# Performance work log

Measured on AMD Instinct MI355X. Metric: run time of the kernel, lower is better.

## Reference

```python
"""One post-norm DeepNorm hybrid decoder layer with parallel head groups.

The mixing width is split into two head groups that read the same input x:
  group A: causal sliding-window (128) grouped-query attention with learned
           per-head attention sinks, computed in banded 128-query blocks;
  group B: DSA-style sparse attention. A lightweight indexer scores every
           causal key, I[t,s] = sum_h w[t,h] * relu(q_idx[t,h] . k_idx[s]).
           Each query keeps the top min(256, L/4) keys, gathers them and
           attends to them with shared-key/value (MQA) attention.
Each group's output is multiplied by a SiLU gate path of the group's width.
The gated outputs are concatenated and passed through one output projection.
The layer output is LayerNorm(alpha * x + y).

Inputs:
  x          (BATCH, SEQ, D_MODEL) float32
  positions  (BATCH, SEQ) int32
  per-layer parameters, each stacked over DEPTH.
Output:      (BATCH, SEQ, D_MODEL)
"""
import jax, jax.numpy as jnp
from jax import lax
import numpy as np

D_MODEL = 1024
BATCH = 2
SEQ = 8192
DEPTH = 1

HEAD_DIM = 64
D_MIX = D_MODEL
SWA_WIDTH = D_MIX // 2
SWA_Q_HEADS = SWA_WIDTH // HEAD_DIM
SWA_KV_HEADS = 2
SWA_GROUP = SWA_Q_HEADS // SWA_KV_HEADS
DSA_WIDTH = D_MIX - SWA_WIDTH
DSA_Q_HEADS = DSA_WIDTH // HEAD_DIM
IDX_HEADS = 4
IDX_DIM = 64
WINDOW = 128
BLOCK = 128
TOPK_MAX = 256
ROPE_THETA = 10000.0
LN_EPS = 1e-5
ALPHA = (2.0 * DEPTH) ** 0.25
BETA = (8.0 * DEPTH) ** -0.25
COLUMN_SIZES = (
    SWA_Q_HEADS * HEAD_DIM,
    SWA_KV_HEADS * HEAD_DIM,
    SWA_KV_HEADS * HEAD_DIM,
    SWA_WIDTH,
    DSA_Q_HEADS * HEAD_DIM,
    HEAD_DIM,
    HEAD_DIM,
    DSA_WIDTH,
    IDX_HEADS * IDX_DIM,
    IDX_DIM,
    IDX_HEADS,
)
VALUE_COLUMNS = (2, 6)
N_COLS = sum(COLUMN_SIZES)


def rope(x, pos):
    d = x.shape[-1]
    inv = ROPE_THETA ** (-jnp.arange(0, d, 2, dtype=jnp.float32) / d)
    ang = pos.astype(jnp.float32)[:, :, None, None] * inv
    cos, sin = jnp.cos(ang), jnp.sin(ang)
    x1, x2 = jnp.split(x.astype(jnp.float32), 2, axis=-1)
    return jnp.concatenate([x1 * cos - x2 * sin, x2 * cos + x1 * sin], axis=-1).astype(x.dtype)


def layer_norm(x, g, b):
    xf = x.astype(jnp.float32)
    mu = jnp.mean(xf, axis=-1, keepdims=True)
    var = jnp.mean(jnp.square(xf - mu), axis=-1, keepdims=True)
    y = (xf - mu) * lax.rsqrt(var + LN_EPS) * g.astype(jnp.float32) + b.astype(jnp.float32)
    return y.astype(x.dtype)


def sliding_window_sink_attention(q, k, v, sinks):
    b, s, _, d = q.shape
    nb = s // BLOCK
    qb = q.reshape(b, nb, BLOCK, SWA_KV_HEADS, SWA_GROUP, d)

    def with_prev(t):
        t = t.reshape(b, nb, BLOCK, SWA_KV_HEADS, d)
        prev = jnp.pad(t[:, :-1], ((0, 0), (1, 0), (0, 0), (0, 0), (0, 0)))
        return jnp.concatenate([prev, t], axis=2)

    kk, vv = with_prev(k), with_prev(v)
    logits = jnp.einsum('bnqgrd,bnkgd->bngrqk', qb, kk).astype(jnp.float32) * (d ** -0.5)
    blk = jnp.arange(nb)[:, None, None]
    qpos = blk * BLOCK + jnp.arange(BLOCK)[None, :, None]
    kpos = (blk - 1) * BLOCK + jnp.arange(2 * BLOCK)[None, None, :]
    rel = qpos - kpos
    mask = (rel >= 0) & (rel < WINDOW) & (kpos >= 0)
    logits = jnp.where(mask[None, :, None, None], logits, -jnp.inf)
    sink = jnp.broadcast_to(
        sinks.astype(jnp.float32).reshape(SWA_KV_HEADS, SWA_GROUP)[None, None, :, :, None, None],
        logits.shape[:-1] + (1,))
    probs = jax.nn.softmax(jnp.concatenate([logits, sink], axis=-1), axis=-1)[..., :-1]
    out = jnp.einsum('bngrqk,bnkgd->bnqgrd', probs.astype(v.dtype), vv)
    return out.reshape(b, s, SWA_Q_HEADS * d)


def dsa_sparse_attention(q, k, v, q_idx, k_idx, w_idx):
    b, s, h, d = q.shape
    n_sel = min(TOPK_MAX, s // 4)
    nb = s // BLOCK
    key_pos = jnp.arange(s)

    def to_blocks(t):
        return jnp.moveaxis(t.reshape((b, nb, BLOCK) + t.shape[2:]), 1, 0)

    def one_block(args):
        qb, qib, wb, tpos = args
        rel = jax.nn.relu(jnp.einsum('bqhd,bsd->bqhs', qib, k_idx).astype(jnp.float32))
        score = jnp.einsum('bqhs,bqh->bqs', rel, wb.astype(jnp.float32))
        causal = key_pos[None, :] <= tpos[:, None]
        score = jnp.where(causal[None], score, -jnp.inf)
        _, idx = lax.top_k(score, n_sel)
        k_sel = jax.vmap(lambda kk, ii: kk[ii])(k, idx)
        v_sel = jax.vmap(lambda vv, ii: vv[ii])(v, idx)
        logits = jnp.einsum('bqhd,bqkd->bhqk', qb, k_sel).astype(jnp.float32) * (d ** -0.5)
        valid = idx <= tpos[None, :, None]
        logits = jnp.where(valid[:, None], logits, -jnp.inf)
        p = jax.nn.softmax(logits, axis=-1).astype(v.dtype)
        return jnp.einsum('bhqk,bqkd->bqhd', p, v_sel)

    qpos = jnp.arange(s).reshape(nb, BLOCK)
    out = lax.map(one_block, (to_blocks(q), to_blocks(q_idx), to_blocks(w_idx), qpos))
    return jnp.moveaxis(out, 0, 1).reshape(b, s, h * d)


def hybrid_layer(x, positions, w_in, b_in, sinks, w_out, b_out, ln_gain, ln_bias):
    b, s, _ = x.shape
    hcat = jnp.einsum('bsd,dc->bsc', x, w_in) + b_in
    splits = np.cumsum(COLUMN_SIZES)[:-1].tolist()
    aq, ak, av, ag, bq, bk, bv, bg, iq, ik, iw = jnp.split(hcat, splits, axis=-1)
    aq = rope(aq.reshape(b, s, SWA_Q_HEADS, HEAD_DIM), positions)
    ak = rope(ak.reshape(b, s, SWA_KV_HEADS, HEAD_DIM), positions)
    av = av.reshape(b, s, SWA_KV_HEADS, HEAD_DIM)
    a_out = sliding_window_sink_attention(aq, ak, av, sinks) * jax.nn.silu(ag)
    bq = rope(bq.reshape(b, s, DSA_Q_HEADS, HEAD_DIM), positions)
    bk = rope(bk.reshape(b, s, 1, HEAD_DIM), positions)[:, :, 0]
    iq = rope(iq.reshape(b, s, IDX_HEADS, IDX_DIM), positions)
    ik = rope(ik.reshape(b, s, 1, IDX_DIM), positions)[:, :, 0]
    iw = iw * (IDX_HEADS ** -0.5 * IDX_DIM ** -0.5)
    b_mix = dsa_sparse_attention(bq, bk, bv, iq, ik, iw) * jax.nn.silu(bg)
    y = jnp.einsum('bsc,cd->bsd', jnp.concatenate([a_out, b_mix], axis=-1), w_out) + b_out
    return layer_norm(ALPHA * x + y, ln_gain, ln_bias)


def setup_inputs(seed: int = 0) -> dict:
    key = jax.random.key(seed)
    ks = jax.random.split(key, 9)
    x = jax.random.normal(ks[0], (BATCH, SEQ, D_MODEL), jnp.float32)
    positions = jnp.broadcast_to(jnp.arange(SEQ, dtype=jnp.int32), (BATCH, SEQ))
    col_scale = jnp.concatenate([
        jnp.full((n,), BETA if i in VALUE_COLUMNS else 1.0, jnp.float32)
        for i, n in enumerate(COLUMN_SIZES)])
    w_in = jax.random.normal(ks[1], (DEPTH, D_MODEL, N_COLS), jnp.float32) * (D_MODEL ** -0.5) * col_scale
    b_in = 0.02 * jax.random.normal(ks[2], (DEPTH, N_COLS), jnp.float32)
    swa_sinks = jax.random.normal(ks[3], (DEPTH, SWA_Q_HEADS), jnp.float32)
    w_out = jax.random.normal(ks[4], (DEPTH, D_MIX, D_MODEL), jnp.float32) * (D_MIX ** -0.5) * BETA
    b_out = 0.02 * jax.random.normal(ks[5], (DEPTH, D_MODEL), jnp.float32)
    ln_gain = 1.0 + 0.02 * jax.random.normal(ks[6], (DEPTH, D_MODEL), jnp.float32)
    ln_bias = 0.02 * jax.random.normal(ks[7], (DEPTH, D_MODEL), jnp.float32)
    return {"x": x, "positions": positions, "w_in": w_in, "b_in": b_in,
            "swa_sinks": swa_sinks, "w_out": w_out, "b_out": b_out,
            "ln_gain": ln_gain, "ln_bias": ln_bias}


def reference(x, positions, w_in, b_in, swa_sinks, w_out, b_out, ln_gain, ln_bias):
    h = x
    for layer in range(DEPTH):
        h = hybrid_layer(h, positions, w_in[layer], b_in[layer], swa_sinks[layer],
                         w_out[layer], b_out[layer], ln_gain[layer], ln_bias[layer])
    return h
```

## Files before the change

kernel.hip:

```cpp
#include <hip/hip_runtime.h>
#include <hip/hip_cooperative_groups.h>
#include <cstdio>
#include <cstdint>
namespace cg = cooperative_groups;
namespace pg8 {
#define PG8_LAS __attribute__((address_space(3)))
typedef unsigned short bf16_t;
typedef short bf16x8 __attribute__((ext_vector_type(8)));
typedef float f32x4 __attribute__((ext_vector_type(4)));
typedef unsigned u32x4 __attribute__((ext_vector_type(4)));
constexpr int BM = 256, BK = 64, HALF = 128, HTB = HALF * BK * 2  , STAGE_BYTES = 8 * HTB, NXCD = 8, WGM = 8;

__host__ __device__ __forceinline__ int lds_byte(int r, int c) { const int st = (r >> 4) * 2 + (c >> 5), rr = r & 15, cc = c & 31, ob = rr * 64 + cc * 2; return st * 1024 + (ob ^ (((ob >> 9) & 1) << 5)); }
__host__ __device__ __forceinline__ void stage_rc(int b, int& R, int& C) { const int st = b / 1024, sb = b % 1024, swz = sb ^ (((sb >> 9) & 1) << 5); R = (st >> 1) * 16 + swz / 64; C = (st & 1) * 32 + (swz % 64) / 2; }
__host__ __device__ __forceinline__ int perm32(int rho) { const int n = rho >> 4, i = rho & 15; return 8 * (i >> 2) + 4 * n + (i & 3); }

struct Unit { int pm, pn; };
struct Gemm { const bf16_t* A; const bf16_t* Bt; int M, N, K; };

struct StaticOrder {
    int nM, nN, nwg, G, c;
    __host__ __device__ void init(int M, int N, int G_, int c_) { nM = M / BM; nN = N / BM; nwg = nM * nN; G = G_; c = c_; }
    __host__ __device__ bool next(int i, Unit& u) const {
        const long L = (long)i * G + c; if (L >= nwg) return false;
// ... 90 lines not shown
            PG8_LDB(B1, 1, 1); PG8_STAGE(PG8_SB(1, 0), b3, voffB);
            PG8_BAR; PG8_WAIT_L(0); PG8_MMA(0, 1, At, B1); PG8_BAR;
            PG8_LDA(At, 1, 1); PG8_STAGE(PG8_SA(1, 0), a3, voffA);
            PG8_BAR; PG8_WAIT_L(0); PG8_MMA(1, 0, At, B0); PG8_BAR; PG8_SCHED;
            PG8_STAGE(PG8_SB(1, 1), b3 + hstep, voffB);
            PG8_WAIT_V(6); PG8_BAR; PG8_MMA(1, 1, At, B1); PG8_BAR;
            }
        }
        if constexpr (ALIGN_EPI) { if (wr == 0) PG8_BAR; }
        if constexpr (!Epi::AFTER_DRAIN) { E(acc, cur, wr, wc, fr, fq); S.done(cur); }
        if (!has_next) break;
#pragma unroll
        for (int a = 0; a < 2; ++a)
#pragma unroll
            for (int b = 0; b < 2; ++b)
#pragma unroll
                for (int m = 0; m < 4; ++m)
#pragma unroll
                    for (int n = 0; n < 2; ++n) acc[a][b][m][n] = (f32x4){0.f, 0.f, 0.f, 0.f};
        cur = nxt; cA = nA; cB = nB; ++ui;
        if constexpr (ALIGN_EPI) { if (wr == 1) PG8_BAR; }
    }
    PG8_WAIT_V(0);
    if constexpr (!ALIGN_EPI) { if (wr == 0) PG8_BAR; }
    PG8_BAR;
    if constexpr (Epi::AFTER_DRAIN) { E.fused(acc, cur, wr, wc, fr, fq, lds, wid, lane); S.done(cur); }
#undef PG8_SA
#undef PG8_SB
#undef PG8_STAGE
#undef PG8_LDA
#undef PG8_LDB
#undef PG8_MMA
#undef PG8_WAIT_V
#undef PG8_WAIT_L
#undef PG8_BAR
#undef PG8_SCHED
}
}
#define LAS __attribute__((address_space(3)))
typedef unsigned short bf16_t;
typedef short bf16x8 __attribute__((ext_vector_type(8)));
typedef short s16x4 __attribute__((ext_vector_type(4)));
typedef float f32x4 __attribute__((ext_vector_type(4)));
typedef float f32x2 __attribute__((ext_vector_type(2)));
typedef float f32x16 __attribute__((ext_vector_type(16)));
typedef unsigned u32x4 __attribute__((ext_vector_type(4)));
typedef unsigned u32x2 __attribute__((ext_vector_type(2)));
using pg8::cvt_pk_bf16;

constexpr int SEQ = 8192, NB = 2, M = NB * SEQ, DM = 1024, NCOL = 2756, NPAD = 2816, HP = 2752;
constexpr int C_AQ = 0, C_AK = 512, C_AV = 640, C_AG = 768, C_BQ = 1280, C_BK = 1792, C_BV = 1856, C_BG = 1920, C_IQ = 2432, C_IK = 2688, C_IW = 2752;
constexpr float LOG2E = 1.4426950408889634f, QSCALE = 0.125f * LOG2E, LN_EPS = 1e-5f;
constexpr float ALPHA = 1.189207115002721f;
constexpr size_t MiB = 1u << 20;
constexpr size_t WS_CTL = 0, WS_BTIN = 2 * MiB, WS_BTOUT = 8 * MiB, WS_CS = 10 * MiB, WS_IW = 14 * MiB, WS_NSEL = 15 * MiB, WS_SEL = 16 * MiB,
                 WS_XN = 24 * MiB, WS_H = 56 * MiB, WS_MIX = 142 * MiB, WS_YPRE = 174 * MiB, WS_END = 238 * MiB;
constexpr int LDS_BYTES = 160768;
constexpr int NTHREADS = 512, NWAVES = 8;
#define MFMA32(a, b, c) __builtin_amdgcn_mfma_f32_32x32x16_bf16((a), (b), (c), 0, 0, 0)
#define LDSWAIT() asm volatile("s_waitcnt lgkmcnt(0)" ::: "memory")

__device__ __forceinline__ int crow(int i, int h) { return (i & 3) + 8 * (i >> 2) + 4 * h; }
__device__ __forceinline__ int swap45(int c) { return (c & ~48) | ((c & 16) << 1) | ((c & 32) >> 1); }
__device__ __forceinline__ float bf2f(unsigned short b) { return __uint_as_float((unsigned)b << 16); }
__device__ __forceinline__ bf16x8 ldg16(const bf16_t* p) { return *(const bf16x8*)p; }
__device__ __forceinline__ bf16x8 pack8(const f32x16& x, int s) {
  u32x4 p; p.x = cvt_pk_bf16(x[8 * s + 0], x[8 * s + 1]); p.y = cvt_pk_bf16(x[8 * s + 2], x[8 * s + 3]); p.z = cvt_pk_bf16(x[8 * s + 4], x[8 * s + 5]); p.w = cvt_pk_bf16(x[8 * s + 6], x[8 * s + 7]);
  return __builtin_bit_cast(bf16x8, p);
}
__device__ __forceinline__ float relu1(float x) { return __builtin_amdgcn_fmed3f(x, 0.f, __builtin_inff()); }
__device__ __forceinline__ s16x4 tr_read(LAS unsigned char* p) { return __builtin_amdgcn_ds_read_tr16_b64_v4i16((LAS s16x4*)p); }

struct Args { const float* x; const int* pos; const float* w_in; const float* b_in; const float* sinks; const float* w_out; const float* b_out; const float* ln_g; const float* ln_b;
              float* out; unsigned char* ws; };

__device__ __forceinline__ void p0_transpose_item(const float* W, int N, bf16_t* WT, bool perm, LAS float* scr, int item, int nblk, int lane) {
  const int kb = item / nblk, nb = item % nblk, k0 = 64 * kb, n0 = 32 * nb;
  const int nn = n0 + (lane & 31);
#pragma unroll 8
  for (int i = 0; i < 32; ++i) { const int kk = 2 * i + (lane >> 5); scr[kk * 33 + (lane & 31)] = nn < N ? W[(size_t)(k0 + kk) * N + nn] : 0.f; }
  LDSWAIT();
  const int c = lane & 7;
#pragma unroll
  for (int j = 0; j < 4; ++j) { const int n = (lane >> 3) + 8 * j; const LAS float* s = scr + (8 * c) * 33 + n;
    u32x4 o; o.x = cvt_pk_bf16(s[0 * 33], s[1 * 33]); o.y = cvt_pk_bf16(s[2 * 33], s[3 * 33]); o.z = cvt_pk_bf16(s[4 * 33], s[5 * 33]); o.w = cvt_pk_bf16(s[6 * 33], s[7 * 33]);
    const int grow = perm ? swap45(n0 + n) : (n0 + n);
    *(u32x4*)(WT + (size_t)grow * 1024 + k0 + 8 * c) = o; }
  LDSWAIT();
}
__device__ __forceinline__ void p0_prologue(const Args& a, LAS unsigned char* lds) {
  const int tid = threadIdx.x, lane = tid & 63, wid = tid >> 6;
  const int gw = blockIdx.x * NWAVES + wid, NGW = gridDim.x * NWAVES;
  LAS float* scr = (LAS float*)(lds + wid * 16384);
  bf16_t* BTIN = (bf16_t*)(a.ws + WS_BTIN); bf16_t* BTOUT = (bf16_t*)(a.ws + WS_BTOUT);
  constexpr int NBI = NPAD / 32, I_IN = 16 * NBI, I_OUT = 16 * 32;
  for (int it = gw; it < I_IN + I_OUT; it += NGW) {
    if (it < I_IN) p0_transpose_item(a.w_in, NCOL, BTIN, true, scr, it, NBI, lane);
    else p0_transpose_item(a.w_out, DM, BTOUT, false, scr, it - I_IN, 32, lane);
  }
  const int gt = blockIdx.x * NTHREADS + tid, NGT = gridDim.x * NTHREADS;
  bf16_t* XN = (bf16_t*)(a.ws + WS_XN);
  for (int i = gt; i < M * DM / 8; i += NGT) {
    const f32x4 v0 = *(const f32x4*)(a.x + (size_t)i * 8), v1 = *(const f32x4*)(a.x + (size_t)i * 8 + 4);
    u32x4 o; o.x = cvt_pk_bf16(v0[0], v0[1]); o.y = cvt_pk_bf16(v0[2], v0[3]); o.z = cvt_pk_bf16(v1[0], v1[1]); o.w = cvt_pk_bf16(v1[2], v1[3]);
    *(u32x4*)(XN + (size_t)i * 8) = o;
  }
  f32x2* CS = (f32x2*)(a.ws + WS_CS);
  for (int i = gt; i < M * 32; i += NGT) {
    const int row = i >> 5, j = i & 31;
    const float inv = exp2f(-(float)j * (13.287712379549449f / 32.0f));
    const float ang = (float)a.pos[row] * inv;
    CS[i] = (f32x2){cosf(ang), sinf(ang)};
  }
}

struct EpiInProj {
  static constexpr bool PERM = false, AFTER_DRAIN = false;
  bf16_t* H; float* IW; const float* bias; const f32x2* CS;
  __device__ __forceinline__ void operator()(const f32x4 (&acc)[2][2][4][2], const pg8::Unit& u, int wr, int wc, int fr, int fq) const {
    const int row0 = u.pm * 256 + wr * 64 + fr;
    const int dloc = 16 * (wc & 1) + 4 * fq;
#pragma unroll
    for (int bj = 0; bj < 2; ++bj) {
      const int G = 4 * u.pn + 2 * bj + (wc >> 1);
      if (G >= 44) continue;
      const int col1 = 64 * G + dloc;
      if (G == 43) {
        if (dloc == 0) {
          const f32x4 b1 = *(const f32x4*)(bias + col1);
#pragma unroll
          for (int ai = 0; ai < 2; ++ai)
#pragma unroll
            for (int m = 0; m < 4; ++m) { const int row = row0 + 128 * ai + 16 * m; *(f32x4*)(IW + (size_t)row * 4) = (acc[ai][bj][m][0] + b1) * 0.0625f; }
        }
        continue;
      }
      const f32x4 b1 = *(const f32x4*)(bias + col1), b2 = *(const f32x4*)(bias + col1 + 32);
      const bool rope = (G < 10) || (G >= 20 && G < 29) || (G >= 38);
      const bool silu = (G >= 12 && G < 20) || (G >= 30 && G < 38);
      const float sc = ((G < 8) || (G >= 20 && G < 28)) ? QSCALE : 1.0f;
#pragma unroll
      for (int ai = 0; ai < 2; ++ai)
#pragma unroll
        for (int m = 0; m < 4; ++m) {
          const int row = row0 + 128 * ai + 16 * m;
          f32x4 v1 = acc[ai][bj][m][0] + b1, v2 = acc[ai][bj][m][1] + b2;
          if (rope) {
            const f32x4 cs0 = *(const f32x4*)((const float*)CS + ((size_t)row * 32 + dloc) * 2), cs1 = *(const f32x4*)((const float*)CS + ((size_t)row * 32 + dloc) * 2 + 4);
            const f32x4 c = {cs0[0], cs0[2], cs1[0], cs1[2]}, s = {cs0[1], cs0[3], cs1[1], cs1[3]};
            const f32x4 o1 = v1 * c - v2 * s, o2 = v2 * c + v1 * s;
            v1 = o1 * sc; v2 = o2 * sc;
          } else if (silu) {
#pragma unroll
            for (int i = 0; i < 4; ++i) { v1[i] = v1[i] / (1.0f + __expf(-v1[i])); v2[i] = v2[i] / (1.0f + __expf(-v2[i])); }
          }
          u32x2 w1, w2; w1.x = cvt_pk_bf16(v1[0], v1[1]); w1.y = cvt_pk_bf16(v1[2], v1[3]); w2.x = cvt_pk_bf16(v2[0], v2[1]); w2.y = cvt_pk_bf16(v2[2], v2[3]);
          bf16_t* p = H + (size_t)row * HP + col1;
          *(u32x2*)p = w1; *(u32x2*)(p + 32) = w2;
        }
    }
  }
};
struct EpiOutProj {
  static constexpr bool PERM = false, AFTER_DRAIN = false;
  float* Y; const float* bias; const float* x;
  __device__ __forceinline__ void operator()(const f32x4 (&acc)[2][2][4][2], const pg8::Unit& u, int wr, int wc, int fr, int fq) const {
    const int row0 = u.pm * 256 + wr * 64 + fr, col0 = u.pn * 256 + wc * 32 + 4 * fq;
#pragma unroll
    for (int bj = 0; bj < 2; ++bj)
#pragma unroll
      for (int n = 0; n < 2; ++n) { const int col = col0 + 128 * bj + 16 * n; const f32x4 bv = *(const f32x4*)(bias + col);
#pragma unroll
        for (int ai = 0; ai < 2; ++ai)
#pragma unroll
          for (int m = 0; m < 4; ++m) { const size_t off = (size_t)(row0 + 128 * ai + 16 * m) * DM + col;
            *(f32x4*)(Y + off) = acc[ai][bj][m][n] + bv + ALPHA * *(const f32x4*)(x + off); } }
  }
};
__device__ __forceinline__ void swa_unit(LAS unsigned char* lds, int u, const bf16_t* H, const float* sinks, bf16_t* MIX) {
  const int tid = threadIdx.x, lane = tid & 63, wid = __builtin_amdgcn_readfirstlane(tid >> 6), r = lane & 31, h = lane >> 5;
  const int g = u & 1, qb = (u >> 1) & 127, b = u >> 8;
  const size_t rowbase = (size_t)b * SEQ;
  const int t00 = qb * 64, kbase = t00 - 128;
  for (int i = tid; i < 192 * 8; i += NTHREADS) {
    const int kl = i >> 3, piece = i & 7, key = kbase + kl;
    u32x4 v = {0u, 0u, 0u, 0u};
    if (key >= 0) v = *(const u32x4*)(H + (rowbase + key) * HP + C_AV + g * 64 + piece * 8);
    *(LAS u32x4*)(lds + kl * 128 + piece * 16) = v;
  }
  __syncthreads();
  const int r4 = wid & 3, sub = wid >> 2, hq = g * 4 + r4, t0 = t00 + 32 * sub;
  bf16x8 Bq[4];
#pragma unroll
  for (int ks = 0; ks < 4; ++ks) Bq[ks] = ldg16(H + (rowbase + t0 + r) * HP + C_AQ + hq * 64 + 16 * ks + 8 * h);
  f32x16 S[5];
#pragma unroll
  for (int tl = 0; tl < 5; ++tl) {
    const int key = t0 - 128 + 32 * tl + r, kc = key < 0 ? 0 : key;
    f32x16 acc;
#pragma unroll
    for (int i = 0; i < 16; ++i) acc[i] = 0.f;
#pragma unroll
    for (int ks = 0; ks < 4; ++ks) { const bf16x8 A = ldg16(H + (rowbase + kc) * HP + C_AK + g * 64 + 16 * ks + 8 * h); acc = MFMA32(A, Bq[ks], acc); }
    S[tl] = acc;
  }
  const float sk = sinks[hq] * LOG2E;
  float mx = sk;
#pragma unroll
  for (int tl = 0; tl < 5; ++tl)
#pragma unroll
    for (int i = 0; i < 16; ++i) {
      const int rel = r + 128 - 32 * tl - crow(i, h), key = t0 + r - rel;
      const bool valid = rel >= 0 && rel < 128 && key >= 0;
      S[tl][i] = valid ? S[tl][i] : -INFINITY;
      mx = fmaxf(mx, S[tl][i]);
    }
  mx = fmaxf(mx, __shfl_xor(mx, 32));
  float sum = 0.f;
#pragma unroll
  for (int tl = 0; tl < 5; ++tl)
#pragma unroll
    for (int i = 0; i < 16; ++i) { const float p = exp2f(S[tl][i] - mx); S[tl][i] = p; sum += p; }
  sum += __shfl_xor(sum, 32);
  sum += exp2f(sk - mx);
  const float rs = 1.0f / sum;
  f32x16 O[2];
#pragma unroll
  for (int dt = 0; dt < 2; ++dt)
#pragma unroll
    for (int i = 0; i < 16; ++i) O[dt][i] = 0.f;
  const int i16 = lane & 15, q4 = i16 >> 2, p4 = i16 & 3, g16 = (lane >> 4) & 1;
  LAS unsigned char* vb = lds + (32 * sub + 4 * h + q4) * 128 + (16 * g16 + 4 * p4) * 2;
#pragma unroll
  for (int tl = 0; tl < 5; ++tl)
#pragma unroll
    for (int s = 0; s < 2; ++s) {
      const bf16x8 P = pack8(S[tl], s);
#pragma unroll
      for (int dt = 0; dt < 2; ++dt) {
        LAS unsigned char* p = vb + (32 * tl + 16 * s) * 128 + dt * 64;
        const s16x4 lo = tr_read(p), hi = tr_read(p + 8 * 128);
        const bf16x8 A2 = __builtin_shufflevector(lo, hi, 0, 1, 2, 3, 4, 5, 6, 7);
        O[dt] = MFMA32(A2, P, O[dt]);
      }
    }
  const size_t row = rowbase + t0 + r;
#pragma unroll
  for (int dt = 0; dt < 2; ++dt)
#pragma unroll
    for (int g4 = 0; g4 < 4; ++g4) {
      const int d = 32 * dt + 8 * g4 + 4 * h;
      const u32x2 gt = *(const u32x2*)(H + row * HP + C_AG + hq * 64 + d);
      const float o0 = O[dt][4 * g4 + 0] * rs * __uint_as_float(gt.x << 16), o1 = O[dt][4 * g4 + 1] * rs * __uint_as_float(gt.x & 0xffff0000u);
      const float o2 = O[dt][4 * g4 + 2] * rs * __uint_as_float(gt.y << 16), o3 = O[dt][4 * g4 + 3] * rs * __uint_as_float(gt.y & 0xffff0000u);
      u32x2 w; w.x = cvt_pk_bf16(o0, o1); w.y = cvt_pk_bf16(o2, o3);
      *(u32x2*)(MIX + row * DM + hq * 64 + d) = w;
    }
  __syncthreads();
}

constexpr int LC = 960, L_SCR = 32 * LC * 4, L_CNT = L_SCR + 8 * 4608, L_TAU = L_CNT + 128, L_WL = L_TAU + 128, L_UNIT = L_WL + 512, L_BAR = L_UNIT + 64;
static_assert(L_BAR + 64 <= LDS_BYTES, "LDS map");
__device__ __forceinline__ void radix_pass2(LAS unsigned* L, unsigned n, LAS unsigned* hist, int shift_hi, unsigned& prefix, unsigned& mask, unsigned& kk, unsigned& kept, int lane) {
#pragma unroll 1
  for (int p = 0; p < 2; ++p) {
    const int shift = shift_hi - 8 * p;
    *(LAS u32x4*)(hist + 4 * lane) = (u32x4){0u, 0u, 0u, 0u};
    LDSWAIT();
    for (unsigned i = 4u * lane; i < n; i += 256u) {
      const u32x4 e4 = *(LAS u32x4*)(L + i);
#pragma unroll
      for (int j = 0; j < 4; ++j) { const unsigned e = e4[j]; if (i + j < n && (e & mask) == prefix) __hip_atomic_fetch_add(hist + ((e >> shift) & 255u), 1u, __ATOMIC_RELAXED, __HIP_MEMORY_SCOPE_WORKGROUP); }
    }
    LDSWAIT();
    const u32x4 hb = *(LAS u32x4*)(hist + 4 * lane);
    const unsigned s4 = hb.x + hb.y + hb.z + hb.w;
    unsigned incl = s4;
#pragma unroll
    for (int o = 1; o < 64; o <<= 1) { const unsigned t = __shfl_down(incl, o); if (lane + o < 64) incl += t; }
    unsigned run = incl - s4;
    bool found = false; unsigned Bl = 0u, abl = 0u, bcl = 0u;
#pragma unroll
    for (int bb = 3; bb >= 0; --bb) { const unsigned c = hb[bb]; if (!found && run < kk && run + c >= kk) { found = true; Bl = 4u * lane + bb; abl = run; bcl = c; } run += c; }
    const unsigned long long fm = __ballot(found);
    const int src = __ffsll((long long)fm) - 1;
    const unsigned B = (unsigned)__builtin_amdgcn_readlane((int)Bl, src), above = (unsigned)__builtin_amdgcn_readlane((int)abl, src), bc = (unsigned)__builtin_amdgcn_readlane((int)bcl, src);
    prefix |= B << shift; mask |= 255u << shift;
    kept = (256u - kk) + above + bc;
    kk -= above;
  }
}
__device__ __forceinline__ unsigned compact_ge(LAS unsigned* L, unsigned n, unsigned prefix, int lane) {
  unsigned off = 0u;
  for (unsigned base = 0; base < n; base += 64) {
    const unsigned i = base + lane; const unsigned e = (i < n) ? L[i] : 0u; const bool keep = (i < n) && (e >= prefix);
    const unsigned long long km = __ballot(keep);
    const unsigned pos = off + (unsigned)__popcll(km & ((1ull << lane) - 1ull));
    if (keep) L[pos] = e;
    off += (unsigned)__popcll(km);
  }
  LDSWAIT();
  return off;
}
__device__ __forceinline__ void select_compact(LAS unsigned* L, unsigned n, LAS unsigned* hist, unsigned limit, LAS unsigned* cntp, LAS float* taup, int lane) {
  unsigned prefix = 0u, mask = 0u, kk = 256u, kept = n;
  radix_pass2(L, n, hist, 24, prefix, mask, kk, kept, lane);
  unsigned n1 = compact_ge(L, n, prefix, lane);
  if (n1 > limit) {
    radix_pass2(L, n1, hist, 8, prefix, mask, kk, kept, lane);
    n1 = compact_ge(L, n1, prefix, lane);
  }
  if (lane == 0) {
    const unsigned p19 = prefix & 0xffffe000u;
    const unsigned fb = (p19 & 0x80000000u) ? (p19 ^ 0x80000000u) : ~p19;
    *cntp = n1; *taup = p19 ? __uint_as_float(fb) : -INFINITY;
  }
  LDSWAIT();
}

__device__ __forceinline__ void indexer_unit(LAS unsigned char* lds, int u, const bf16_t* H, const float* IW, unsigned short* SEL, int* NSEL) {
  const int tid = threadIdx.x, lane = tid & 63, wid = __builtin_amdgcn_readfirstlane(tid >> 6), r = lane & 31, h = lane >> 5;
  const int b = u & 1, qblk = 255 - (u >> 1);
  LAS unsigned* lists = (LAS unsigned*)lds;
  LAS float* scr = (LAS float*)(lds + L_SCR + wid * 4608);
  LAS unsigned* hist = (LAS unsigned*)(lds + L_SCR + wid * 4608);
  LAS unsigned* cnt = (LAS unsigned*)(lds + L_CNT);
  LAS float* tau = (LAS float*)(lds + L_TAU);
  LAS float* wl = (LAS float*)(lds + L_WL);
  const int q0 = qblk * 32; const size_t rowbase = (size_t)b * SEQ;
  if (tid < 32) { cnt[tid] = 0u; tau[tid] = -INFINITY; *(LAS f32x4*)(wl + tid * 4) = *(const f32x4*)(IW + (rowbase + q0 + tid) * 4); }
  bf16x8 Aq[4][4];
#pragma unroll
  for (int rt = 0; rt < 4; ++rt)
#pragma unroll
    for (int ks = 0; ks < 4; ++ks) Aq[rt][ks] = ldg16(H + (rowbase + q0 + 8 * rt + (r >> 2)) * HP + C_IQ + (r & 3) * 64 + 16 * ks + 8 * h);
  __syncthreads();
  const int nch = (q0 + 32 + 255) >> 8;
  float mytau = -INFINITY; const int myq = lane & 31, mykh = lane >> 5;
  bf16x8 Bk[4];
#pragma unroll
  for (int ks = 0; ks < 4; ++ks) Bk[ks] = ldg16(H + (rowbase + wid * 32 + r) * HP + C_IK + 16 * ks + 8 * h);
#define IDX_SCORE(c_) do { const int kt0_ = (c_) * 256 + wid * 32; \
    if (kt0_ <= q0 + 31) { \
      _Pragma("unroll") for (int rt = 0; rt < 4; ++rt) { \
        f32x16 acc; \
        _Pragma("unroll") for (int i = 0; i < 16; ++i) acc[i] = 0.f; \
        _Pragma("unroll") for (int ks = 0; ks < 4; ++ks) acc = MFMA32(Aq[rt][ks], Bk[ks], acc); \
        _Pragma("unroll") for (int g = 0; g < 4; ++g) { \
          const int ql = 8 * rt + 2 * g + h; \
          const f32x4 w = *(LAS f32x4*)(wl + ql * 4); \
          float s = w[0] * relu1(acc[4 * g]); \
          s = __builtin_fmaf(w[1], relu1(acc[4 * g + 1]), s); s = __builtin_fmaf(w[2], relu1(acc[4 * g + 2]), s); s = __builtin_fmaf(w[3], relu1(acc[4 * g + 3]), s); \
          scr[ql * 36 + r] = s; } } } } while (0)
  IDX_SCORE(0);
  for (int c = 0; c < nch; ++c) {
    const int kt0 = c * 256 + wid * 32;
    if (c + 1 < nch) {
#pragma unroll
      for (int ks = 0; ks < 4; ++ks) Bk[ks] = ldg16(H + (rowbase + kt0 + 256 + r) * HP + C_IK + 16 * ks + 8 * h);
    }
    if (kt0 <= q0 + 31) {
      LDSWAIT();
      f32x4 e[4];
#pragma unroll
      for (int i = 0; i < 4; ++i) e[i] = *(LAS f32x4*)(scr + myq * 36 + mykh * 16 + 4 * i);
      unsigned m = 0u;
#pragma unroll
      for (int i = 0; i < 4; ++i)
#pragma unroll
        for (int j = 0; j < 4; ++j) asm volatile("v_cmp_ge_f32 vcc, %1, %2\n\tv_addc_co_u32 %0, vcc, %0, %0, vcc" : "+v"(m) : "v"(e[i][j]), "v"(mytau) : "vcc");
      int nv = q0 + myq - (kt0 + 16 * mykh) + 1; nv = nv < 0 ? 0 : (nv > 16 ? 16 : nv);
      m &= (0xffffu << (16 - nv)) & 0xffffu;
      const unsigned np = (unsigned)__popc(m);
      unsigned pos = 0u;
      if (np) pos = __hip_atomic_fetch_add(cnt + myq, np, __ATOMIC_RELAXED, __HIP_MEMORY_SCOPE_WORKGROUP);
      LAS unsigned* lp = lists + myq * LC;
      while (m) {
        const int bb = 31 - __clz((int)m); m ^= 1u << bb;
        const int j = 15 - bb;
        const float sv = scr[myq * 36 + mykh * 16 + j];
        unsigned ub = __float_as_uint(sv); ub = (ub & 0x7fffffffu) ? ub : 0u;
        const unsigned ord = ub ^ ((unsigned)((int)ub >> 31) | 0x80000000u);
        lp[pos] = (ord & 0xffffe000u) | (unsigned)(8191 - (kt0 + 16 * mykh + j)); ++pos;
      }
    }
    __syncthreads();
    const bool last = (c == nch - 1);
    for (int qq = wid; qq < 32; qq += 8) {
      const unsigned n = cnt[qq];
      if (last ? (n > 256u) : (n > (unsigned)(LC - 256))) select_compact(lists + qq * LC, n, hist, last ? 256u : 384u, cnt + qq, tau + qq, lane);
    }
    if (!last) IDX_SCORE(c + 1);
    __syncthreads();
    mytau = tau[myq];
  }
#undef IDX_SCORE
  for (int qq = wid; qq < 32; qq += 8) {
    const unsigned n = cnt[qq]; const size_t row = rowbase + q0 + qq;
#pragma unroll
    for (int i = 0; i < 4; ++i) { const int sl = lane + 64 * i; SEL[row * 256 + sl] = (unsigned)sl < n ? (unsigned short)(8191u - (lists[qq * LC + sl] & 0x1fffu)) : (unsigned short)0; }
    if (lane == 0) NSEL[row] = (int)n;
  }
  __syncthreads();
}

__device__ __forceinline__ void sparse_attn_phase(LAS unsigned char* lds, const bf16_t* H, const unsigned short* SEL, const int* NSEL, bf16_t* MIX) {
  const int tid = threadIdx.x, lane = tid & 63, wid = __builtin_amdgcn_readfirstlane(tid >> 6), r = lane & 31, h = lane >> 5;
  const int gw = blockIdx.x * NWAVES + wid, NGW = gridDim.x * NWAVES;
  LAS unsigned char* vbuf = lds + wid * 8192;
  LAS unsigned char* selb = lds + 65536 + wid * 512;
  const int i16 = lane & 15, q4 = i16 >> 2, p4 = i16 & 3, g16 = (lane >> 4) & 1;
  const unsigned troff = (4 * h + q4) * 128 + (16 * g16 + 4 * p4) * 2;
  const bf16_t* Hk = H + C_BK + 8 * h;
  const bf16_t* Hv = H + C_BV + (lane & 7) * 8;
#define SP_LOAD(A, V, tl) do { \
    const int kidx_ = (int)*(LAS unsigned short*)(selb + 2 * (32 * (tl) + r)); \
    _Pragma("unroll") for (int ks = 0; ks < 4; ++ks) A[ks] = ldg16(Hk + (rowbase + kidx_) * HP + 16 * ks); \
    _Pragma("unroll") for (int i = 0; i < 4; ++i) { const int kiv_ = (int)*(LAS unsigned short*)(selb + 2 * (32 * (tl) + (lane >> 3) + 8 * i)); \
      V[i] = *(const u32x4*)(Hv + (rowbase + kiv_) * HP); } } while (0)
#define SP_COMPUTE(A, V, tl) do { \
    LAS unsigned char* vb = vbuf + ((tl) & 1) * 4096; \
    f32x16 S; \
    _Pragma("unroll") for (int i = 0; i < 16; ++i) S[i] = 0.f; \
    _Pragma("unroll") for (int ks = 0; ks < 4; ++ks) S = MFMA32(A[ks], Bq[ks], S); \
    _Pragma("unroll") for (int i = 0; i < 4; ++i) *(LAS u32x4*)(vb + ((lane >> 3) + 8 * i) * 128 + (lane & 7) * 16) = V[i]; \
    float tm = -INFINITY; \
    _Pragma("unroll") for (int i = 0; i < 16; ++i) { const bool valid = 32 * (tl) + crow(i, h) < n; S[i] = valid ? S[i] : -INFINITY; tm = fmaxf(tm, S[i]); } \
    tm = fmaxf(tm, __shfl_xor(tm, 32)); \
    const float mn = fmaxf(mx, tm), corr = exp2f(mx - mn); \
    mx = mn; \
    float ps = 0.f; \
    _Pragma("unroll") for (int i = 0; i < 16; ++i) { const float p = exp2f(S[i] - mn); S[i] = p; ps += p; } \
    sum = sum * corr + ps; \
    _Pragma("unroll") for (int dt = 0; dt < 2; ++dt) _Pragma("unroll") for (int i = 0; i < 16; ++i) O[dt][i] *= corr; \
    LDSWAIT(); \
    _Pragma("unroll") for (int s = 0; s < 2; ++s) { \
      const bf16x8 P = pack8(S, s); \
      _Pragma("unroll") for (int dt = 0; dt < 2; ++dt) { \
        LAS unsigned char* p = vb + troff + (16 * s) * 128 + dt * 64; \
        const s16x4 lo = tr_read(p), hi = tr_read(p + 8 * 128); \
        const bf16x8 A2 = __builtin_shufflevector(lo, hi, 0, 1, 2, 3, 4, 5, 6, 7); \
        O[dt] = MFMA32(A2, P, O[dt]); } } } while (0)
  for (int row = gw; row < M; row += NGW) {
    const size_t rowbase = (size_t)(row >> 13) * SEQ;
    const int n = __builtin_amdgcn_readfirstlane(NSEL[row]);
    const int nt = (n + 31) >> 5;
    *(LAS u32x2*)(selb + lane * 8) = *(const u32x2*)(SEL + (size_t)row * 256 + lane * 4);
    bf16x8 Bq[4];
#pragma unroll
    for (int ks = 0; ks < 4; ++ks) { bf16x8 v = ldg16(H + (size_t)row * HP + C_BQ + (r & 7) * 64 + 16 * ks + 8 * h); if (r >= 8) v = (bf16x8){0, 0, 0, 0, 0, 0, 0, 0}; Bq[ks] = v; }
    f32x16 O[2];
#pragma unroll
    for (int dt = 0; dt < 2; ++dt)
#pragma unroll
      for (int i = 0; i < 16; ++i) O[dt][i] = 0.f;
    float mx = -INFINITY, sum = 0.f;
    LDSWAIT();
    bf16x8 A0[4], A1[4]; u32x4 V0[4], V1[4];
    SP_LOAD(A0, V0, 0);
    for (int tl = 0; tl < nt; tl += 2) {
      if (tl + 1 < nt) SP_LOAD(A1, V1, tl + 1);
      SP_COMPUTE(A0, V0, tl);
      if (tl + 1 < nt) {
        if (tl + 2 < nt) SP_LOAD(A0, V0, tl + 2);
        SP_COMPUTE(A1, V1, tl + 1);
      }
    }
    sum += __shfl_xor(sum, 32);
    const float rs = 1.0f / sum;
    if (r < 8) {
#pragma unroll
      for (int dt = 0; dt < 2; ++dt)
#pragma unroll
        for (int g4 = 0; g4 < 4; ++g4) {
          const int d = 32 * dt + 8 * g4 + 4 * h;
          const u32x2 gt = *(const u32x2*)(H + (size_t)row * HP + C_BG + r * 64 + d);
          const float o0 = O[dt][4 * g4 + 0] * rs * __uint_as_float(gt.x << 16), o1 = O[dt][4 * g4 + 1] * rs * __uint_as_float(gt.x & 0xffff0000u);
          const float o2 = O[dt][4 * g4 + 2] * rs * __uint_as_float(gt.y << 16), o3 = O[dt][4 * g4 + 3] * rs * __uint_as_float(gt.y & 0xffff0000u);
          u32x2 w; w.x = cvt_pk_bf16(o0, o1); w.y = cvt_pk_bf16(o2, o3);
          *(u32x2*)(MIX + (size_t)row * DM + 512 + r * 64 + d) = w;
        }
    }
    LDSWAIT();
  }
#undef SP_LOAD
#undef SP_COMPUTE
}

__device__ __forceinline__ float wave_sum(float v) {
#pragma unroll
  for (int o = 1; o < 64; o <<= 1) v += __shfl_xor(v, o);
  return v;
}
__device__ __forceinline__ void ln_phase(const float* Y, const float* g, const float* bta, float* out) {
  const int tid = threadIdx.x, lane = tid & 63, wid = tid >> 6;
  const int gw = blockIdx.x * NWAVES + wid, NGW = gridDim.x * NWAVES;
  f32x4 gv[4], bv[4];
#pragma unroll
  for (int j = 0; j < 4; ++j) { gv[j] = *(const f32x4*)(g + 4 * lane + 256 * j); bv[j] = *(const f32x4*)(bta + 4 * lane + 256 * j); }
  for (int row = gw; row < M; row += NGW) {
    const f32x4* yr = (const f32x4*)(Y + (size_t)row * DM) + lane;
    f32x4 v[4]; float s = 0.f;
#pragma unroll
    for (int j = 0; j < 4; ++j) { v[j] = yr[64 * j]; s += (v[j][0] + v[j][1]) + (v[j][2] + v[j][3]); }
    const float mean = wave_sum(s) * (1.f / DM); float s2 = 0.f;
#pragma unroll
    for (int j = 0; j < 4; ++j) { v[j] = v[j] - mean; s2 += (v[j][0] * v[j][0] + v[j][1] * v[j][1]) + (v[j][2] * v[j][2] + v[j][3] * v[j][3]); }
    const float rstd = 1.f / sqrtf(wave_sum(s2) * (1.f / DM) + LN_EPS);
    f32x4* o = (f32x4*)(out + (size_t)row * DM) + lane;
#pragma unroll
    for (int j = 0; j < 4; ++j) o[64 * j] = v[j] * rstd * gv[j] + bv[j];
  }
}

#define XB_TMO      128
#define XB_XCNT(j)  (256  + 64 * (j))
#define XB_XSUB(j)  (1280 + 64 * (j))
#define XB_XGEN(j)  (2304 + 64 * (j))
#define XB_TOP      3328
#define XB_TOPGEN   3392
#define XCD_BAR_WORDS 3456
#define XB_SPIN_CAP (1u << 18)

__device__ __forceinline__ unsigned xb_ld(unsigned* p)              { return __hip_atomic_load(p, __ATOMIC_RELAXED, __HIP_MEMORY_SCOPE_AGENT); }
__device__ __forceinline__ unsigned xb_add(unsigned* p, unsigned v) { return __hip_atomic_fetch_add(p, v, __ATOMIC_RELAXED, __HIP_MEMORY_SCOPE_AGENT); }
__device__ __forceinline__ unsigned xb_xcc_id() { return (unsigned)__builtin_amdgcn_s_getreg((3 << 11) | 20) & 0xFu; }
#define XB_SPIN(cond, bar) do { unsigned _sp = 0; while (cond) { __builtin_amdgcn_s_sleep(1); \
    if ((++_sp & 255u) == 0u) { if (xb_ld(&(bar)[XB_TMO])) break; if (_sp > XB_SPIN_CAP) { atomicAdd(&(bar)[XB_TMO], 1u); break; } } } } while (0)

struct XcdBarrier {
    unsigned* bar; unsigned x;
    volatile LAS unsigned* st;
};

__device__ __forceinline__ XcdBarrier xcd_barrier_post(unsigned* bar, volatile LAS unsigned* st) {
    XcdBarrier b; b.bar = bar; b.x = xb_xcc_id(); b.st = st;
    if (threadIdx.x == 0) (void)xb_add(&bar[XB_XCNT(b.x)], 1u);
    return b;
}
__device__ __forceinline__ void xcd_barrier_complete(unsigned* bar, unsigned x, unsigned& nloc, unsigned& nx) {
    const unsigned G = gridDim.x * gridDim.y * gridDim.z;
    unsigned sum, cnt, mine, sp = 0u;
    for (;;) {
        sum = 0u; cnt = 0u; mine = 0u;
#pragma unroll
        for (unsigned j = 0; j < 16; ++j) { const unsigned c = xb_ld(&bar[XB_XCNT(j)]); sum += c; cnt += (c > 0u) ? 1u : 0u; mine = (j == x) ? c : mine; }
        if (sum == G) break;
        __builtin_amdgcn_s_sleep(1);
        if ((++sp & 255u) == 0u) { if (xb_ld(&bar[XB_TMO])) break; if (sp > XB_SPIN_CAP) { atomicAdd(&bar[XB_TMO], 1u); break; } }
    }
    nloc = mine > 0u ? mine : 1u; nx = cnt > 0u ? cnt : 1u;
}

__device__ __forceinline__ void xcd_barrier(const XcdBarrier& b) {
    asm volatile("s_waitcnt vmcnt(0)" ::: "memory");
    __syncthreads();
    if (threadIdx.x == 0) {
        unsigned* bar = b.bar;
        __builtin_amdgcn_s_waitcnt(0);
        unsigned nloc = b.st[0], nx = b.st[1];
        if (nloc == 0u) { xcd_barrier_complete(bar, b.x, nloc, nx); b.st[0] = nloc; b.st[1] = nx; }
        const unsigned old = xb_add(&bar[XB_XSUB(b.x)], 1u);
        const unsigned gen = old / nloc;
        if (old + 1u == (gen + 1u) * nloc) {
            __builtin_amdgcn_fence(__ATOMIC_RELEASE, "agent");
            asm volatile("s_waitcnt vmcnt(0)" ::: "memory");
            const unsigned og = xb_add(&bar[XB_TOP], 1u);
            const unsigned tg = og / nx;
            if (og + 1u == (tg + 1u) * nx) xb_add(&bar[XB_TOPGEN], 1u);
            else XB_SPIN(xb_ld(&bar[XB_TOPGEN]) == tg, bar);
            __builtin_amdgcn_fence(__ATOMIC_ACQUIRE, "agent");
            xb_add(&bar[XB_XGEN(b.x)], 1u);
            asm volatile("s_waitcnt vmcnt(0)" ::: "memory");
        } else {
            XB_SPIN(xb_ld(&bar[XB_XGEN(b.x)]) == gen, bar);
            __builtin_amdgcn_fence(__ATOMIC_ACQUIRE, "agent");
            asm volatile("s_waitcnt vmcnt(0)" ::: "memory");
        }
    }
    __syncthreads();
}

#ifndef PHMASK
#define PHMASK 255
#endif
#ifndef REPMASK
#define REPMASK 0
#endif
__global__ void __launch_bounds__(NTHREADS, 2) hybrid_fwd(Args a) {
  extern __shared__ __attribute__((aligned(16))) unsigned char lds_raw[];
  LAS unsigned char* lds = (LAS unsigned char*)lds_raw;
  cg::grid_group grid = cg::this_grid();
  const int tid = threadIdx.x;
  if (a.ws == nullptr) grid.sync();
  bf16_t* BTIN = (bf16_t*)(a.ws + WS_BTIN); bf16_t* BTOUT = (bf16_t*)(a.ws + WS_BTOUT);
  bf16_t* XN = (bf16_t*)(a.ws + WS_XN); bf16_t* H = (bf16_t*)(a.ws + WS_H); bf16_t* MIX = (bf16_t*)(a.ws + WS_MIX);
  float* IW = (float*)(a.ws + WS_IW); float* YPRE = (float*)(a.ws + WS_YPRE);
  int* NSEL = (int*)(a.ws + WS_NSEL); unsigned short* SEL = (unsigned short*)(a.ws + WS_SEL);
  unsigned* ctl = (unsigned*)(a.ws + WS_CTL);
  volatile LAS unsigned* bst = (volatile LAS unsigned*)(lds + L_BAR);
  if (tid < 2) bst[tid] = 0u;
  __syncthreads();
  const XcdBarrier bar = xcd_barrier_post(ctl + 1024, bst);
  if (PHMASK & 1) for (int rep = 0; rep < ((REPMASK & 1) ? 2 : 1); ++rep) p0_prologue(a, lds);
  xcd_barrier(bar);
  if (PHMASK & 2) {
    pg8::Gemm g{XN, BTIN, M, NPAD, DM}; pg8::StaticOrder S; S.init(M, NPAD, (int)gridDim.x, (int)blockIdx.x);
    EpiInProj E{H, IW, a.b_in, (const f32x2*)(a.ws + WS_CS)};
    pg8::gemm_phase<EpiInProj, pg8::StaticOrder, true, true>(lds, g, S, E);
  }
  if (REPMASK & 2) {
    pg8::Gemm g{XN, BTIN, M, NPAD, DM}; pg8::StaticOrder S; S.init(M, NPAD, (int)gridDim.x, (int)blockIdx.x);
    EpiInProj E{H, IW, a.b_in, (const f32x2*)(a.ws + WS_CS)};
    pg8::gemm_phase<EpiInProj, pg8::StaticOrder, true, true>(lds, g, S, E);
  }
  xcd_barrier(bar);
  if (PHMASK & 4) {
    LAS int* us = (LAS int*)(lds + L_UNIT);
    if (PHMASK & 64) for (int rep = 0; rep < ((REPMASK & 64) ? 2 : 1); ++rep) for (;;) {
      if (tid == 0) *us = (int)__hip_atomic_fetch_add(ctl + 128 * rep, 1u, __ATOMIC_RELAXED, __HIP_MEMORY_SCOPE_AGENT);
      __syncthreads();
      const int u = *us;
      __syncthreads();
      if (u >= 512) break;
      indexer_unit(lds, u, H, IW, SEL, NSEL);
    }
    if (PHMASK & 128) for (int rep = 0; rep < ((REPMASK & 128) ? 2 : 1); ++rep) for (;;) {
      if (tid == 0) *us = (int)__hip_atomic_fetch_add(ctl + 64 + 128 * rep, 1u, __ATOMIC_RELAXED, __HIP_MEMORY_SCOPE_AGENT);
      __syncthreads();
      const int u = *us;
      __syncthreads();
      if (u >= 512) break;
      swa_unit(lds, u, H, a.sinks, MIX);
    }
  }
  xcd_barrier(bar);
  if (PHMASK & 8) for (int rep = 0; rep < ((REPMASK & 8) ? 2 : 1); ++rep) sparse_attn_phase(lds, H, SEL, NSEL, MIX);
  xcd_barrier(bar);
  if (PHMASK & 16) for (int rep = 0; rep < ((REPMASK & 16) ? 2 : 1); ++rep) {
// ... 31 lines not shown
```

Before: 723.2 us.

## Interleave two sparse-attention queries per wave and use native exp2/rcp intrinsics

The sparse attention phase now has each wave process a pair of query rows at once. Tile loads for one query are interleaved with the MFMA and softmax work of the other, and the loop runs over a fixed 8 tiles instead of ceil(n/32). LDS buffers for V and the selection list are doubled per wave to hold both queries. Separately, SiLU and the sliding-window softmax switch to hardware exp2 and rcp builtins in place of library exp and division. The goal is more memory-latency hiding for the gathered loads, at the cost of more registers, twice the LDS use (which may lower occupancy), and wasted tiles whenever n is below 256.

```diff
diff --git a/kernel.hip b/kernel.hip
--- a/kernel.hip
+++ b/kernel.hip
@@ -266,7 +266,7 @@
             v1 = o1 * sc; v2 = o2 * sc;
           } else if (silu) {
 #pragma unroll
-            for (int i = 0; i < 4; ++i) { v1[i] = v1[i] / (1.0f + __expf(-v1[i])); v2[i] = v2[i] / (1.0f + __expf(-v2[i])); }
+            for (int i = 0; i < 4; ++i) { v1[i] = v1[i] * __builtin_amdgcn_rcpf(1.0f + __builtin_amdgcn_exp2f(-LOG2E * v1[i])); v2[i] = v2[i] * __builtin_amdgcn_rcpf(1.0f + __builtin_amdgcn_exp2f(-LOG2E * v2[i])); }
           }
           u32x2 w1, w2; w1.x = cvt_pk_bf16(v1[0], v1[1]); w1.y = cvt_pk_bf16(v1[2], v1[3]); w2.x = cvt_pk_bf16(v2[0], v2[1]); w2.y = cvt_pk_bf16(v2[2], v2[3]);
           bf16_t* p = H + (size_t)row * HP + col1;
@@ -334,9 +334,9 @@
 #pragma unroll
   for (int tl = 0; tl < 5; ++tl)
 #pragma unroll
-    for (int i = 0; i < 16; ++i) { const float p = exp2f(S[tl][i] - mx); S[tl][i] = p; sum += p; }
+    for (int i = 0; i < 16; ++i) { const float p = __builtin_amdgcn_exp2f(S[tl][i] - mx); S[tl][i] = p; sum += p; }
   sum += __shfl_xor(sum, 32);
-  sum += exp2f(sk - mx);
+  sum += __builtin_amdgcn_exp2f(sk - mx);
   const float rs = 1.0f / sum;
   f32x16 O[2];
 #pragma unroll
@@ -521,19 +521,18 @@
 __device__ __forceinline__ void sparse_attn_phase(LAS unsigned char* lds, const bf16_t* H, const unsigned short* SEL, const int* NSEL, bf16_t* MIX) {
   const int tid = threadIdx.x, lane = tid & 63, wid = __builtin_amdgcn_readfirstlane(tid >> 6), r = lane & 31, h = lane >> 5;
   const int gw = blockIdx.x * NWAVES + wid, NGW = gridDim.x * NWAVES;
-  LAS unsigned char* vbuf = lds + wid * 8192;
-  LAS unsigned char* selb = lds + 65536 + wid * 512;
+  LAS unsigned char* vbuf = lds + wid * 16384;
+  LAS unsigned char* selb = lds + 131072 + wid * 1024;
   const int i16 = lane & 15, q4 = i16 >> 2, p4 = i16 & 3, g16 = (lane >> 4) & 1;
   const unsigned troff = (4 * h + q4) * 128 + (16 * g16 + 4 * p4) * 2;
-  const bf16_t* Hk = H + C_BK + 8 * h;
-  const bf16_t* Hv = H + C_BV + (lane & 7) * 8;
-#define SP_LOAD(A, V, tl) do { \
-    const int kidx_ = (int)*(LAS unsigned short*)(selb + 2 * (32 * (tl) + r)); \
-    _Pragma("unroll") for (int ks = 0; ks < 4; ++ks) A[ks] = ldg16(Hk + (rowbase + kidx_) * HP + 16 * ks); \
-    _Pragma("unroll") for (int i = 0; i < 4; ++i) { const int kiv_ = (int)*(LAS unsigned short*)(selb + 2 * (32 * (tl) + (lane >> 3) + 8 * i)); \
-      V[i] = *(const u32x4*)(Hv + (rowbase + kiv_) * HP); } } while (0)
-#define SP_COMPUTE(A, V, tl) do { \
-    LAS unsigned char* vb = vbuf + ((tl) & 1) * 4096; \
+  const int hk_off = C_BK + 8 * h, hv_off = C_BV + (lane & 7) * 8;
+#define SP_LOAD(A, V, tl, qi) do { \
+    const int kidx_ = (int)*(LAS unsigned short*)(selb + (qi) * 512 + 2 * (32 * (tl) + r)); \
+    _Pragma("unroll") for (int ks = 0; ks < 4; ++ks) A[ks] = ldg16(H + ((rowbase + kidx_) * HP + hk_off + 16 * ks)); \
+    _Pragma("unroll") for (int i = 0; i < 4; ++i) { const int kiv_ = (int)*(LAS unsigned short*)(selb + (qi) * 512 + 2 * (32 * (tl) + (lane >> 3) + 8 * i)); \
+      V[i] = *(const u32x4*)(H + ((rowbase + kiv_) * HP + hv_off)); } } while (0)
+#define SP_COMPUTE(A, V, tl, qi, Bq, O, mx, sum, n) do { \
+    LAS unsigned char* vb = vbuf + (qi) * 8192 + ((tl) & 1) * 4096; \
     f32x16 S; \
     _Pragma("unroll") for (int i = 0; i < 16; ++i) S[i] = 0.f; \
     _Pragma("unroll") for (int ks = 0; ks < 4; ++ks) S = MFMA32(A[ks], Bq[ks], S); \
@@ -555,50 +554,52 @@
         const s16x4 lo = tr_read(p), hi = tr_read(p + 8 * 128); \
         const bf16x8 A2 = __builtin_shufflevector(lo, hi, 0, 1, 2, 3, 4, 5, 6, 7); \
         O[dt] = MFMA32(A2, P, O[dt]); } } } while (0)
-  for (int row = gw; row < M; row += NGW) {
-    const size_t rowbase = (size_t)(row >> 13) * SEQ;
-    const int n = __builtin_amdgcn_readfirstlane(NSEL[row]);
-    const int nt = (n + 31) >> 5;
-    *(LAS u32x2*)(selb + lane * 8) = *(const u32x2*)(SEL + (size_t)row * 256 + lane * 4);
-    bf16x8 Bq[4];
-#pragma unroll
-    for (int ks = 0; ks < 4; ++ks) { bf16x8 v = ldg16(H + (size_t)row * HP + C_BQ + (r & 7) * 64 + 16 * ks + 8 * h); if (r >= 8) v = (bf16x8){0, 0, 0, 0, 0, 0, 0, 0}; Bq[ks] = v; }
-    f32x16 O[2];
+#define SP_STORE(row, O, sum) do { \
+    const float tot_ = sum + __shfl_xor(sum, 32); const float rs = 1.0f / tot_; \
+    if (r < 8) { \
+      _Pragma("unroll") for (int dt = 0; dt < 2; ++dt) _Pragma("unroll") for (int g4 = 0; g4 < 4; ++g4) { \
+          const int d = 32 * dt + 8 * g4 + 4 * h; \
+          const u32x2 gt = *(const u32x2*)(H + (size_t)(row) * HP + C_BG + r * 64 + d); \
+          const float o0 = O[dt][4 * g4 + 0] * rs * __uint_as_float(gt.x << 16), o1 = O[dt][4 * g4 + 1] * rs * __uint_as_float(gt.x & 0xffff0000u); \
+          const float o2 = O[dt][4 * g4 + 2] * rs * __uint_as_float(gt.y << 16), o3 = O[dt][4 * g4 + 3] * rs * __uint_as_float(gt.y & 0xffff0000u); \
+          u32x2 w; w.x = cvt_pk_bf16(o0, o1); w.y = cvt_pk_bf16(o2, o3); \
+          *(u32x2*)(MIX + (size_t)(row) * DM + 512 + r * 64 + d) = w; } } } while (0)
+  for (int pr = gw; pr < M / 2; pr += NGW) {
+    const int row0 = 2 * pr, row1 = row0 + 1;
+    const int rowbase = (row0 >> 13) * SEQ;
+    const int n0 = __builtin_amdgcn_readfirstlane(NSEL[row0]), n1 = __builtin_amdgcn_readfirstlane(NSEL[row1]);
+    *(LAS u32x2*)(selb + lane * 8) = *(const u32x2*)(SEL + (size_t)row0 * 256 + lane * 4);
+    *(LAS u32x2*)(selb + 512 + lane * 8) = *(const u32x2*)(SEL + (size_t)row1 * 256 + lane * 4);
+    bf16x8 Bq0[4], Bq1[4];
+#pragma unroll
+    for (int ks = 0; ks < 4; ++ks) {
+      bf16x8 v0 = ldg16(H + (size_t)row0 * HP + C_BQ + (r & 7) * 64 + 16 * ks + 8 * h), v1 = ldg16(H + (size_t)row1 * HP + C_BQ + (r & 7) * 64 + 16 * ks + 8 * h);
+      if (r >= 8) { v0 = (bf16x8){0, 0, 0, 0, 0, 0, 0, 0}; v1 = v0; }
+      Bq0[ks] = v0; Bq1[ks] = v1; }
+    f32x16 O0[2], O1[2];
 #pragma unroll
     for (int dt = 0; dt < 2; ++dt)
 #pragma unroll
-      for (int i = 0; i < 16; ++i) O[dt][i] = 0.f;
-    float mx = -INFINITY, sum = 0.f;
+      for (int i = 0; i < 16; ++i) { O0[dt][i] = 0.f; O1[dt][i] = 0.f; }
+    float mx0 = -INFINITY, sum0 = 0.f, mx1 = -INFINITY, sum1 = 0.f;
     LDSWAIT();
     bf16x8 A0[4], A1[4]; u32x4 V0[4], V1[4];
-    SP_LOAD(A0, V0, 0);
-    for (int tl = 0; tl < nt; tl += 2) {
-      if (tl + 1 < nt) SP_LOAD(A1, V1, tl + 1);
-      SP_COMPUTE(A0, V0, tl);
-      if (tl + 1 < nt) {
-        if (tl + 2 < nt) SP_LOAD(A0, V0, tl + 2);
-        SP_COMPUTE(A1, V1, tl + 1);
-      }
-    }
-    sum += __shfl_xor(sum, 32);
-    const float rs = 1.0f / sum;
-    if (r < 8) {
-#pragma unroll
-      for (int dt = 0; dt < 2; ++dt)
-#pragma unroll
-        for (int g4 = 0; g4 < 4; ++g4) {
-          const int d = 32 * dt + 8 * g4 + 4 * h;
-          const u32x2 gt = *(const u32x2*)(H + (size_t)row * HP + C_BG + r * 64 + d);
-          const float o0 = O[dt][4 * g4 + 0] * rs * __uint_as_float(gt.x << 16), o1 = O[dt][4 * g4 + 1] * rs * __uint_as_float(gt.x & 0xffff0000u);
-          const float o2 = O[dt][4 * g4 + 2] * rs * __uint_as_float(gt.y << 16), o3 = O[dt][4 * g4 + 3] * rs * __uint_as_float(gt.y & 0xffff0000u);
-          u32x2 w; w.x = cvt_pk_bf16(o0, o1); w.y = cvt_pk_bf16(o2, o3);
-          *(u32x2*)(MIX + (size_t)row * DM + 512 + r * 64 + d) = w;
-        }
-    }
+    SP_LOAD(A0, V0, 0, 0);
+#pragma unroll 1
+    for (int tl = 0; tl < 8; ++tl) {
+      SP_LOAD(A1, V1, tl, 1);
+      SP_COMPUTE(A0, V0, tl, 0, Bq0, O0, mx0, sum0, n0);
+      const int tn = tl < 7 ? tl + 1 : 7;
+      SP_LOAD(A0, V0, tn, 0);
+      SP_COMPUTE(A1, V1, tl, 1, Bq1, O1, mx1, sum1, n1);
+    }
+    SP_STORE(row0, O0, sum0);
+    SP_STORE(row1, O1, sum1);
     LDSWAIT();
   }
 #undef SP_LOAD
 #undef SP_COMPUTE
+#undef SP_STORE
 }
 
 __device__ __forceinline__ float wave_sum(float v) {
```

Result: no change. 711.8 us (-1.6%).
